# Optimization experiments

Hardware: AMD Instinct MI355X
Metric: run time of the kernel (lower is better)

## Reference

```python
"""Hybrid diffusion / flow-matching backbone layer over latent tokens with a context prefix.

One trunk layer (DEPTH of them, stacked weights) = two adaLN-modulated residual sub-layers:
  1) parallel token-mixer branches with sigmoid-gated merge (Griffin-style):
     - branch A: multi-head latent attention (DeepSeek-V3 style low-rank q / kv, decoupled
       rotary key with 2-D axial rotary over the latent grid, QK-norm); latent queries attend
       in one softmax to all latent keys + all context keys, context queries attend to context keys.
     - branch B: FNet Fourier mixing: Re(FFT2 over (positions, group channels)) per channel group,
       context and latent as separate sequences, then a linear map.
     One combined input projection feeds both branches and their gates; one output projection.
  2) expert-choice routed SwiGLU mixture of experts (16 experts, capacity factor 2), each
     sample's latent tokens (and each sample's context tokens) routed as their own set.
Inputs:  x (BATCH, SEQ, D_MODEL), c (BATCH, D_MODEL), ctx (BATCH, CTX_LEN, D_MODEL), c_ctx (D_MODEL,)
Output:  latent stream (BATCH, SEQ, D_MODEL)
"""
import jax, jax.numpy as jnp
from jax import lax

D_MODEL = 1024
BATCH = 32
SEQ = 2048
DEPTH = 1

GRID_W = 64
CTX_LEN = 256
MLA_HEADS = 8
QK_NOPE = 64
QK_ROPE = 32
QK_DIM = QK_NOPE + QK_ROPE
V_DIM = 64
Q_LORA = 384
KV_LORA = 256
ROPE_THETA = 10000.0
Q_BLOCK = 128
F_GROUPS = 4
F_GROUP_DIM = 128
D_F = F_GROUPS * F_GROUP_DIM
OFF_Q = 0
OFF_KV = OFF_Q + Q_LORA
OFF_KPE = OFF_KV + KV_LORA
OFF_F = OFF_KPE + QK_ROPE
OFF_GA = OFF_F + D_F
OFF_GB = OFF_GA + D_MODEL
N_IN = OFF_GB + D_MODEL
N_EXPERTS = 16
D_EXPERT = 512
CAPACITY_FACTOR = 2
EPS = 1e-6


def _rms(x, g):
    xf = x.astype(jnp.float32)
    y = xf * lax.rsqrt(jnp.mean(xf * xf, axis=-1, keepdims=True) + EPS)
    return (y * g.astype(jnp.float32)).astype(x.dtype)


def _modulate(h, shift, scale):
    return h * (1.0 + scale) + shift


def _axial_tables(pos_row, pos_col, dtype):
    half = QK_ROPE // 2
    n_freq = half // 2
    inv_freq = 1.0 / (ROPE_THETA ** (jnp.arange(n_freq, dtype=jnp.float32) / n_freq))

    def tab(pos):
        ang = pos.astype(jnp.float32)[:, None] * inv_freq[None, :]
        ang = jnp.concatenate([ang, ang], axis=-1)[None, :, None, :]
        return jnp.cos(ang).astype(dtype), jnp.sin(ang).astype(dtype)

    cr, sr = tab(pos_row)
    cc, scol = tab(pos_col)
    return cr, sr, cc, scol


def _rope_axis(x, cos, sin):
    x1, x2 = jnp.split(x, 2, axis=-1)
    return x * cos + jnp.concatenate([-x2, x1], axis=-1) * sin


def _rope_2d(x, tabs):
    cr, sr, cc, scol = tabs
    xr, xc = jnp.split(x, 2, axis=-1)
    return jnp.concatenate([_rope_axis(xr, cr, sr), _rope_axis(xc, cc, scol)], axis=-1)


def _mla_qkv(p, q_a_g, kv_a_g, w_q_up, w_kv_up, q_g, k_g, tabs):
    """p: combined projection (B, T, N_IN). Returns q, k (B,T,H,QK_DIM), v (B,T,H,V_DIM)."""
    B, T, _ = p.shape
    cq = _rms(p[..., OFF_Q:OFF_KV], q_a_g)
    ckv = _rms(p[..., OFF_KV:OFF_KPE], kv_a_g)
    k_pe = p[..., OFF_KPE:OFF_F]
    q = (cq @ w_q_up).reshape(B, T, MLA_HEADS, QK_DIM)
    kv = (ckv @ w_kv_up).reshape(B, T, MLA_HEADS, QK_NOPE + V_DIM)
    k_nope, v = kv[..., :QK_NOPE], kv[..., QK_NOPE:]
    k = jnp.concatenate([k_nope, jnp.broadcast_to(k_pe[:, :, None, :], (B, T, MLA_HEADS, QK_ROPE))], axis=-1)
    q = _rms(q, q_g)
    k = _rms(k, k_g)
    if tabs is not None:
        q = jnp.concatenate([q[..., :QK_NOPE], _rope_2d(q[..., QK_NOPE:], tabs)], axis=-1)
        k = jnp.concatenate([k[..., :QK_NOPE], _rope_2d(k[..., QK_NOPE:], tabs)], axis=-1)
    return q, k, v


def _attend_dense(q, k, v):
    s = jnp.einsum('bqhd,bkhd->bhqk', q, k, preferred_element_type=jnp.float32) * (QK_DIM ** -0.5)
    pr = jax.nn.softmax(s, axis=-1).astype(v.dtype)
    return jnp.einsum('bhqk,bkhd->bqhd', pr, v)


def _attend_latent(q, k_lat, v_lat, k_ctx, v_ctx):
    """Latent queries: one softmax over all latent keys + all context keys, swept in query blocks."""
    B, T, H, _ = q.shape
    k_all = jnp.concatenate([k_lat, k_ctx], axis=1)
    v_all = jnp.concatenate([v_lat, v_ctx], axis=1)
    nb = T // Q_BLOCK
    qb = jnp.moveaxis(q.reshape(B, nb, Q_BLOCK, H, QK_DIM), 1, 0)
    o = lax.map(lambda qi: _attend_dense(qi, k_all, v_all), qb)
    return jnp.moveaxis(o, 0, 1).reshape(B, T, H * V_DIM)


def _fourier(f):
    """Re(FFT2) over (positions, channels) of each channel group; f (B, T, D_F)."""
    B, T, _ = f.shape
    fg = f.reshape(B, T, F_GROUPS, F_GROUP_DIM).astype(jnp.float32)
    y = jnp.fft.fft2(fg, axes=(1, 3), norm="ortho").real
    return y.reshape(B, T, D_F).astype(f.dtype)


def _expert_choice(h, w_r, w_g, w_u, w_d):
    """Each expert picks its top-C tokens of each sample's set; h (B, T, D)."""
    B, T, D = h.shape
    cap = (CAPACITY_FACTOR * T) // N_EXPERTS
    logits = jnp.einsum('btd,de->bte', h, w_r, preferred_element_type=jnp.float32)
    aff = jax.nn.softmax(logits, axis=-1)
    gate, idx = lax.top_k(jnp.swapaxes(aff, 1, 2), cap)
    xe = jax.vmap(lambda hb, ib: hb[ib])(h, idx)
    a = jnp.einsum('becd,edf->becf', xe, w_g)
    u = jnp.einsum('becd,edf->becf', xe, w_u)
    ye = jnp.einsum('becf,efd->becd', jax.nn.silu(a) * u, w_d) * gate[..., None].astype(h.dtype)
    return jax.vmap(lambda yb, ib: jnp.zeros((T, D), yb.dtype).at[ib.reshape(-1)].add(yb.reshape(-1, D)))(ye, idx)


def _merge(p, attn_o, four_o, w_o_attn, w_fourier, w_out):
    ga = jax.nn.sigmoid(p[..., OFF_GA:OFF_GB])
    gb = jax.nn.sigmoid(p[..., OFF_GB:N_IN])
    return (ga * (attn_o @ w_o_attn) + gb * (four_o @ w_fourier)) @ w_out


def setup_inputs(seed: int = 0) -> dict:
    key = jax.random.key(seed)
    ks = jax.random.split(key, 24)
    L, D = DEPTH, D_MODEL

    def nrm(k, shape, fan_in, mult=1.0):
        return jax.random.normal(k, shape, jnp.float32) * (mult * fan_in ** -0.5)

    def gain(k, shape):
        return 1.0 + 0.02 * jax.random.normal(k, shape, jnp.float32)

    return {
        "x": jax.random.normal(ks[0], (BATCH, SEQ, D), jnp.float32),
        "c": jax.random.normal(ks[1], (BATCH, D), jnp.float32),
        "ctx": jax.random.normal(ks[2], (BATCH, CTX_LEN, D), jnp.float32),
        "c_ctx": 0.5 * jax.random.normal(ks[3], (D,), jnp.float32),
        "w_mod": nrm(ks[4], (L, D, 6 * D), D, 0.5),
        "b_mod": 0.02 * jax.random.normal(ks[5], (L, 6 * D), jnp.float32),
        "norm1_g": gain(ks[6], (L, D)),
        "w_in": nrm(ks[7], (L, D, N_IN), D),
        "q_a_norm_g": gain(ks[8], (L, Q_LORA)),
        "kv_a_norm_g": gain(ks[9], (L, KV_LORA)),
        "w_q_up": nrm(ks[10], (L, Q_LORA, MLA_HEADS * QK_DIM), Q_LORA),
        "w_kv_up": nrm(ks[11], (L, KV_LORA, MLA_HEADS * (QK_NOPE + V_DIM)), KV_LORA),
        "q_norm_g": gain(ks[12], (L, QK_DIM)),
        "k_norm_g": gain(ks[13], (L, QK_DIM)),
        "w_o_attn": nrm(ks[14], (L, MLA_HEADS * V_DIM, D), MLA_HEADS * V_DIM),
        "w_fourier": nrm(ks[15], (L, D_F, D), D_F),
        "w_out": nrm(ks[16], (L, D, D), D),
        "norm2_g": gain(ks[17], (L, D)),
        "w_router": nrm(ks[18], (L, D, N_EXPERTS), D),
        "w_e_gate": nrm(ks[19], (L, N_EXPERTS, D, D_EXPERT), D),
        "w_e_up": nrm(ks[20], (L, N_EXPERTS, D, D_EXPERT), D),
        "w_e_down": nrm(ks[21], (L, N_EXPERTS, D_EXPERT, D), D_EXPERT),
    }


def reference(x, c, ctx, c_ctx, w_mod, b_mod, norm1_g, w_in, q_a_norm_g, kv_a_norm_g,
              w_q_up, w_kv_up, q_norm_g, k_norm_g, w_o_attn, w_fourier, w_out, norm2_g,
              w_router, w_e_gate, w_e_up, w_e_down):
    T = x.shape[1]
    rows = T // GRID_W
    pos_row = jnp.repeat(jnp.arange(rows, dtype=jnp.int32), GRID_W)
    pos_col = jnp.tile(jnp.arange(GRID_W, dtype=jnp.int32), rows)
    tabs = _axial_tables(pos_row, pos_col, x.dtype)
    s_lat = jax.nn.silu(c)
    s_ctx = jax.nn.silu(c_ctx)

    for l in range(DEPTH):
        last = l == DEPTH - 1
        mod_l = (s_lat @ w_mod[l] + b_mod[l])[:, None, :]
        mod_c = s_ctx @ w_mod[l] + b_mod[l]
        sh1, sc1, g1, sh2, sc2, g2 = jnp.split(mod_l, 6, axis=-1)
        csh1, csc1, cg1, csh2, csc2, cg2 = jnp.split(mod_c, 6, axis=-1)

        h = _modulate(_rms(x, norm1_g[l]), sh1, sc1)
        hc = _modulate(_rms(ctx, norm1_g[l]), csh1, csc1)
        p = h @ w_in[l]
        pc = hc @ w_in[l]
        mla_w = (q_a_norm_g[l], kv_a_norm_g[l], w_q_up[l], w_kv_up[l], q_norm_g[l], k_norm_g[l])
        q, k, v = _mla_qkv(p, *mla_w, tabs)
        qc, kc, vc = _mla_qkv(pc, *mla_w, None)
        attn_lat = _attend_latent(q, k, v, kc, vc)
        four_lat = _fourier(p[..., OFF_F:OFF_GA])
        x = x + g1 * _merge(p, attn_lat, four_lat, w_o_attn[l], w_fourier[l], w_out[l])

        if not last:
            B = ctx.shape[0]
            attn_ctx = _attend_dense(qc, kc, vc).reshape(B, CTX_LEN, MLA_HEADS * V_DIM)
            four_ctx = _fourier(pc[..., OFF_F:OFF_GA])
            ctx = ctx + cg1 * _merge(pc, attn_ctx, four_ctx, w_o_attn[l], w_fourier[l], w_out[l])

        moe_w = (w_router[l], w_e_gate[l], w_e_up[l], w_e_down[l])
        h2 = _modulate(_rms(x, norm2_g[l]), sh2, sc2)
        x = x + g2 * _expert_choice(h2, *moe_w)
        if not last:
            hc2 = _modulate(_rms(ctx, norm2_g[l]), csh2, csc2)
            ctx = ctx + cg2 * _expert_choice(hc2, *moe_w)
    return x
```

## Files before the change

### kernel.hip

```cpp
#include <hip/hip_runtime.h>
#include <hip/hip_cooperative_groups.h>
#include <cstdio>
#include <cstring>
#include <cstdint>
namespace cg = cooperative_groups;

#define DI __device__ __forceinline__
typedef unsigned short bf16_t;
typedef short bf16x8 __attribute__((ext_vector_type(8)));
typedef float f32x16 __attribute__((ext_vector_type(16)));
#define MFMA(a, b, c) __builtin_amdgcn_mfma_f32_32x32x16_bf16((a), (b), (c), 0, 0, 0)

constexpr int NB = 32, SEQ = 2048, DM = 1024, NT = NB * SEQ, CTXL = 256, NC = NB * CTXL;
constexpr int NH = 8, QKD = 96, VD = 64, QL = 384, KVL = 256, NKEY = SEQ + CTXL;
constexpr int N_IN = 3232, NINP = 3328;
constexpr int NE = 16, DE = 512, CAP = 256;
constexpr float EPS = 1e-6f;
constexpr int LDQKV = 672, LDCKV = 288;
constexpr int NTH = 512, NWV = 8;
constexpr int SMEM_BYTES = 147456;

struct TJob {
  const float* src; bf16_t* dst; const float* scale;
  int K, ldS, n_off, n_cnt, dst_row0, mode, batch, tiles_n, tile_start, pad0;
// ... 818 lines not shown
      *(uint2*)(oda + vt * 32 + 8 * q + 4 * hh) = ou;
      uint2 ov; ov.x = pk_bf16(ob[vt][4 * q] * invb, ob[vt][4 * q + 1] * invb); ov.y = pk_bf16(ob[vt][4 * q + 2] * invb, ob[vt][4 * q + 3] * invb);
      *(uint2*)(odb + vt * 32 + 8 * q + 4 * hh) = ov;
    }
}

DI void phase4(const Params& p, char* smem) {
  const int t = tid_(), lane = t & 63, w = t >> 6, r = lane & 31, hh = lane >> 5;
  const int nDft = 64, nAlt = 4, nAtt = 128;
  const int xcd = blockIdx.x & 7, jl = blockIdx.x >> 3, nl = gridDim.x >> 3;
  for (int it = jl; it < nDft + nAlt + nAtt; it += nl) {
    if (it < nDft) {
      const int bl = it >> 4, rem = it & 15, ct = rem >> 3, kt = rem & 7, b = xcd * 4 + bl;
      const int wm = w & 3, wn = w >> 2;
      const bf16_t* Ab = p.ABt + (size_t)(b * 512 + ct * 256) * 4096;
      const bf16_t* Cb = p.posM + (size_t)kt * 128 * 2048;
      const bf16_t* Sb = p.posM + (size_t)(1152 + kt * 128) * 2048;
      f32x16 acc1[2][2], acc2[2][2];
#pragma unroll
      for (int a = 0; a < 2; ++a)
#pragma unroll
        for (int c = 0; c < 2; ++c) { acc1[a][c] = zero16(); acc2[a][c] = zero16(); }
      float dummy = 0.f;
      gemm8s3(acc1, [&](int row) { return Ab + (size_t)row * 4096; }, [&](int row) { return Cb + (size_t)row * 2048; }, 2048, smem);
      gemm8s3(acc2, [&](int row) { return Ab + (size_t)row * 4096 + 2048; }, [&](int row) { return Sb + (size_t)row * 2048; }, 2048, smem);
      const float sc = 1.f / 512.f;
#pragma unroll
      for (int tm = 0; tm < 2; ++tm)
#pragma unroll
        for (int tn = 0; tn < 2; ++tn) {
          const int kpos = kt * 128 + wn * 64 + tn * 32 + r;
          const int moff = ct * 256 + wm * 64 + tm * 32 + 4 * hh;
          if (kpos <= 1024) {
            bf16_t* d = p.four_o + (size_t)(b * SEQ + kpos) * 512 + moff;
#pragma unroll
            for (int q = 0; q < 4; ++q) {
              uint2 ou; ou.x = pk_bf16((acc1[tm][tn][4 * q] - acc2[tm][tn][4 * q]) * sc, (acc1[tm][tn][4 * q + 1] - acc2[tm][tn][4 * q + 1]) * sc);
              ou.y = pk_bf16((acc1[tm][tn][4 * q + 2] - acc2[tm][tn][4 * q + 2]) * sc, (acc1[tm][tn][4 * q + 3] - acc2[tm][tn][4 * q + 3]) * sc);
              *(uint2*)(d + 8 * q) = ou;
            }
          }
          if (kpos >= 1 && kpos <= 1023) {
            bf16_t* d = p.four_o + (size_t)(b * SEQ + 2048 - kpos) * 512 + moff;
#pragma unroll
            for (int q = 0; q < 4; ++q) {
              uint2 ou; ou.x = pk_bf16((acc1[tm][tn][4 * q] + acc2[tm][tn][4 * q]) * sc, (acc1[tm][tn][4 * q + 1] + acc2[tm][tn][4 * q + 1]) * sc);
              ou.y = pk_bf16((acc1[tm][tn][4 * q + 2] + acc2[tm][tn][4 * q + 2]) * sc, (acc1[tm][tn][4 * q + 3] + acc2[tm][tn][4 * q + 3]) * sc);
              *(uint2*)(d + 8 * q) = ou;
            }
          }
        }
    } else if (it < nDft + nAlt) {
      const int b = xcd * 4 + (it - nDft);
      const int tl_ = tid_();
      const int lane_ = tl_ & 63;
      for (int m = tl_ >> 6; m < 512; m += NWV) {
        const bf16_t* rowp = p.ABt + (size_t)(b * 512 + m) * 4096 + lane_ * 8;
        float sacc = 0.f;
#pragma unroll
        for (int i = 0; i < 4; ++i) {
          const uint4 u = *(const uint4*)(rowp + 512 * i);
          sacc += (bf_lo(u.x) - bf_hi(u.x)) + (bf_lo(u.y) - bf_hi(u.y)) + (bf_lo(u.z) - bf_hi(u.z)) + (bf_lo(u.w) - bf_hi(u.w));
        }
        sacc = wave_sum(sacc);
        if (lane_ == 0) p.four_o[(size_t)(b * SEQ + 1024) * 512 + m] = f2bf(sacc * (1.f / 512.f));
      }
    } else {
      attn_item64(p, xcd * 128 + (it - nDft - nAlt), smem);
    }
  }
}

DI void phase5(const Params& p, char* smem) {
  const int t = tid_();
  const int xcd = blockIdx.x & 7, jl = blockIdx.x >> 3, nl = gridDim.x >> 3;
  for (int L = jl; L < 256; L += nl) {
    const int tokTile = xcd * 64 + (L >> 5) * 8 + (L & 7), nt = (L >> 3) & 3;
    f32x16 acc1[2][2], acc2[2][2];
#pragma unroll
    for (int a = 0; a < 2; ++a)
#pragma unroll
      for (int c = 0; c < 2; ++c) { acc1[a][c] = zero16(); acc2[a][c] = zero16(); }
    float dummy = 0.f;
    {
      const bf16_t* Ab = p.WoT + (size_t)nt * 256 * 512; const bf16_t* Bb = p.attn_o + (size_t)tokTile * 128 * 512;
      gemm8s3(acc1, [&](int row) { return Ab + (size_t)row * 512; }, [&](int row) { return Bb + (size_t)row * 512; }, 512, smem);
    }
    {
      const bf16_t* Ab = p.WfT + (size_t)nt * 256 * 512; const bf16_t* Bb = p.four_o + (size_t)tokTile * 128 * 512;
      gemm8s3(acc2, [&](int row) { return Ab + (size_t)row * 512; }, [&](int row) { return Bb + (size_t)row * 512; }, 512, smem);
    }
    {
      char* t1 = smem; char* t2 = smem + 128 * 528;
      const int ch = t & 31, r0 = t >> 5;
      stage_tile<2, 2, 4, 2>(acc1, t1, 528, [](float v) { return v; });
      stage_tile<2, 2, 4, 2>(acc2, t2, 528, [](float v) { return v; });
      lds_sync();
#pragma unroll
      for (int hb = 0; hb < 2; ++hb) {
        uint4 gav[4], gbv[4];
#pragma unroll
        for (int i = 0; i < 4; ++i) {
          const size_t tok = (size_t)tokTile * 128 + r0 + 16 * (hb * 4 + i);
          gav[i] = *(const uint4*)(p.pg + tok * 2048 + nt * 256 + ch * 8); gbv[i] = *(const uint4*)(p.pg + tok * 2048 + 1024 + nt * 256 + ch * 8);
        }
#pragma unroll
        for (int i = 0; i < 4; ++i) {
          const int row = r0 + 16 * (hb * 4 + i);
          const size_t tok = (size_t)tokTile * 128 + row;
          const uint4 u1 = *(const uint4*)(t1 + row * 528 + ch * 16), u2 = *(const uint4*)(t2 + row * 528 + ch * 16);
          const uint4 ga = gav[i], gb = gbv[i];
          uint4 o;
          o.x = pk_bf16(bf_lo(ga.x) * bf_lo(u1.x) + bf_lo(gb.x) * bf_lo(u2.x), bf_hi(ga.x) * bf_hi(u1.x) + bf_hi(gb.x) * bf_hi(u2.x));
          o.y = pk_bf16(bf_lo(ga.y) * bf_lo(u1.y) + bf_lo(gb.y) * bf_lo(u2.y), bf_hi(ga.y) * bf_hi(u1.y) + bf_hi(gb.y) * bf_hi(u2.y));
          o.z = pk_bf16(bf_lo(ga.z) * bf_lo(u1.z) + bf_lo(gb.z) * bf_lo(u2.z), bf_hi(ga.z) * bf_hi(u1.z) + bf_hi(gb.z) * bf_hi(u2.z));
          o.w = pk_bf16(bf_lo(ga.w) * bf_lo(u1.w) + bf_lo(gb.w) * bf_lo(u2.w), bf_hi(ga.w) * bf_hi(u1.w) + bf_hi(gb.w) * bf_hi(u2.w));
          *(uint4*)(p.m + tok * DM + nt * 256 + ch * 8) = o;
        }
      }
      lds_sync();
    }
  }
}

DI void phase6(const Params& p, char* smem) {
  const int t = tid_(), lane = t & 63, w = t >> 6, r = lane & 31, hh = lane >> 5;
  const int wm = w & 1, wn = w >> 1;
  const int xcd = blockIdx.x & 7, jl = blockIdx.x >> 3, nl = gridDim.x >> 3;
  for (int L = jl; L < 128; L += nl) {
    const int tokTile = xcd * 32 + (L >> 5) * 8 + (L & 7), nt = (L >> 3) & 3;
    f32x16 acc[4][2];
#pragma unroll
    for (int a = 0; a < 4; ++a)
#pragma unroll
      for (int c = 0; c < 2; ++c) acc[a][c] = zero16();
    float dummy = 0.f;
    const bf16_t* Wb = p.WoutT + (size_t)nt * 256 * DM; const bf16_t* Mb = p.m + (size_t)tokTile * 256 * DM;
    gemm8<4, 2, 2, 4, false>(acc, [&](int row) { return Wb + (size_t)row * DM; }, [&](int row) { return Mb + (size_t)row * DM; }, DM, smem, dummy);
    const int tc_ = tid_();
    const int ch = tc_ & 63, r0 = tc_ >> 6;
    const float4 g = *(const float4*)(p.mod + (tokTile >> 3) * 6144 + 2048 + nt * 256 + ch * 4);
#pragma unroll
    for (int tn = 0; tn < 2; ++tn) {
      const size_t obase = ((size_t)tokTile * 256 + tn * 32) * DM + nt * 256 + ch * 4;
#pragma unroll
      for (int tm = 0; tm < 4; ++tm) {
        char* d = smem + (wn * 32 + r) * 1040 + (wm * 128 + tm * 32 + 4 * hh) * 4;
#pragma unroll
        for (int q = 0; q < 4; ++q) *(float4*)(d + 32 * q) = make_float4(acc[tm][tn][4 * q], acc[tm][tn][4 * q + 1], acc[tm][tn][4 * q + 2], acc[tm][tn][4 * q + 3]);
      }
      lds_sync();
#pragma unroll
      for (int hb = 0; hb < 2; ++hb) {
        float4 xv[8];
#pragma unroll
        for (int i = 0; i < 8; ++i) {
          const int row = r0 + 8 * (hb * 8 + i);
          xv[i] = *(const float4*)(p.x + obase + (size_t)((row >> 5) * 64 + (row & 31)) * DM);
        }
#pragma unroll
        for (int i = 0; i < 8; ++i) {
          const int row = r0 + 8 * (hb * 8 + i);
          const float4 a = *(const float4*)(smem + row * 1040 + ch * 16);
          uint2 ob; ob.x = pk_bf16(xv[i].x + g.x * a.x, xv[i].y + g.y * a.y); ob.y = pk_bf16(xv[i].z + g.z * a.z, xv[i].w + g.w * a.w);
          *(uint2*)(p.x1b + obase + (size_t)((row >> 5) * 64 + (row & 31)) * DM) = ob;
        }
      }
      lds_sync();
    }
  }
}

DI void phase7(const Params& p, char* smem) {
  const int t = tid_(), lane = t & 63, w = t >> 6;
  float* wr = (float*)smem;
  for (int idx = t; idx < DM * NE; idx += NTH) { const int d = idx >> 4, e = idx & 15; wr[e * DM + d] = p.w_router[idx]; }
  __syncthreads();
  const int gw = blockIdx.x * NWV + w, nw = gridDim.x * NWV;
  auto router = [&](const float4 (&v)[4], int R) {
    asm volatile("" ::: "memory");
    float a[16];
#pragma unroll
    for (int e = 0; e < 16; ++e) {
      float s = 0.f;
#pragma unroll
      for (int i = 0; i < 4; ++i) { const float4 wv = *(const float4*)(wr + e * DM + lane * 4 + 256 * i); s += v[i].x * wv.x + v[i].y * wv.y + v[i].z * wv.z + v[i].w * wv.w; }
      a[e] = s;
      if ((e & 3) == 3) __builtin_amdgcn_sched_barrier(0);
    }
    float a8[8], a4[4], a2[2], a1;
    {
      const bool up = lane & 32;
#pragma unroll
      for (int j = 0; j < 8; ++j) { const float send = up ? a[j] : a[j + 8]; const float keep = up ? a[j + 8] : a[j]; a8[j] = keep + __shfl_xor(send, 32); }
    }
    {
      const bool up = lane & 16;
#pragma unroll
      for (int j = 0; j < 4; ++j) { const float send = up ? a8[j] : a8[j + 4]; const float keep = up ? a8[j + 4] : a8[j]; a4[j] = keep + __shfl_xor(send, 16); }
    }
    {
      const bool up = lane & 8;
#pragma unroll
      for (int j = 0; j < 2; ++j) { const float send = up ? a4[j] : a4[j + 2]; const float keep = up ? a4[j + 2] : a4[j]; a2[j] = keep + __shfl_xor(send, 8); }
    }
    {
      const bool up = lane & 4;
      const float send = up ? a2[0] : a2[1]; const float keep = up ? a2[1] : a2[0]; a1 = keep + __shfl_xor(send, 4);
    }
    a1 += __shfl_xor(a1, 2);
    a1 += __shfl_xor(a1, 1);
    float mx = a1;
#pragma unroll
    for (int o = 4; o <= 32; o <<= 1) mx = fmaxf(mx, __shfl_xor(mx, o));
    const float ex = __expf(a1 - mx);
    float sm = ex;
#pragma unroll
    for (int o = 4; o <= 32; o <<= 1) sm += __shfl_xor(sm, o);
    if ((lane & 3) == 0) {
      const int e = (lane >> 2) & 15;
      p.aff[((size_t)((R >> 11) * NE + e)) * SEQ + (R & 2047)] = ex / sm;
    }
  };
  for (int R0 = gw; R0 < NT; R0 += 2 * nw) {
    const int R1 = R0 + nw;
    const bool has1 = R1 < NT;
    const bf16_t* src0 = p.x1b + (size_t)R0 * DM;
    const bf16_t* src1 = p.x1b + (size_t)(has1 ? R1 : R0) * DM;
    const float* md0 = p.mod + (R0 >> 11) * 6144;
    const float* md1 = p.mod + ((has1 ? R1 : R0) >> 11) * 6144;
    float4 v0[4], v1[4]; float s0 = 0.f, s1 = 0.f;
#pragma unroll
    for (int i = 0; i < 4; ++i) {
      const uint2 u0 = *(const uint2*)(src0 + lane * 4 + 256 * i), u1 = *(const uint2*)(src1 + lane * 4 + 256 * i);
      v0[i] = make_float4(bf_lo(u0.x), bf_hi(u0.x), bf_lo(u0.y), bf_hi(u0.y)); v1[i] = make_float4(bf_lo(u1.x), bf_hi(u1.x), bf_lo(u1.y), bf_hi(u1.y));
    }
#pragma unroll
    for (int i = 0; i < 4; ++i) { s0 += v0[i].x * v0[i].x + v0[i].y * v0[i].y + v0[i].z * v0[i].z + v0[i].w * v0[i].w; s1 += v1[i].x * v1[i].x + v1[i].y * v1[i].y + v1[i].z * v1[i].z + v1[i].w * v1[i].w; }
    s0 = wave_sum(s0); s1 = wave_sum(s1);
    const float r0 = rsqrtf(s0 * (1.f / DM) + EPS), r1 = rsqrtf(s1 * (1.f / DM) + EPS);
#pragma unroll
    for (int i = 0; i < 4; ++i) {
      const int d = lane * 4 + 256 * i;
      const float4 g = *(const float4*)(p.norm2_g + d);
      {
        const float4 sh = *(const float4*)(md0 + 3072 + d), sc = *(const float4*)(md0 + 4096 + d);
        v0[i].x = v0[i].x * r0 * g.x * (1.f + sc.x) + sh.x; v0[i].y = v0[i].y * r0 * g.y * (1.f + sc.y) + sh.y;
        v0[i].z = v0[i].z * r0 * g.z * (1.f + sc.z) + sh.z; v0[i].w = v0[i].w * r0 * g.w * (1.f + sc.w) + sh.w;
        uint2 o; o.x = pk_bf16(v0[i].x, v0[i].y); o.y = pk_bf16(v0[i].z, v0[i].w);
        *(uint2*)(p.h2 + (size_t)R0 * DM + d) = o;
      }
      if (has1) {
        const float4 sh = *(const float4*)(md1 + 3072 + d), sc = *(const float4*)(md1 + 4096 + d);
        v1[i].x = v1[i].x * r1 * g.x * (1.f + sc.x) + sh.x; v1[i].y = v1[i].y * r1 * g.y * (1.f + sc.y) + sh.y;
        v1[i].z = v1[i].z * r1 * g.z * (1.f + sc.z) + sh.z; v1[i].w = v1[i].w * r1 * g.w * (1.f + sc.w) + sh.w;
        uint2 o; o.x = pk_bf16(v1[i].x, v1[i].y); o.y = pk_bf16(v1[i].z, v1[i].w);
        *(uint2*)(p.h2 + (size_t)R1 * DM + d) = o;
      }
    }
    SB_;
    router(v0, R0);
    SB_;
    if (has1) router(v1, R1);
    SB_;
  }
}

DI void phase8(const Params& p) {
  const int t_ = tid_(); const int lane = t_ & 63, w = t_ >> 6;
  const int gw = w * gridDim.x + blockIdx.x, nw = gridDim.x * NWV;
  for (int pr = gw; pr < NB * NE; pr += nw) {
    const float* a = p.aff + (size_t)pr * SEQ;
    unsigned u[32];
#pragma unroll
    for (int q = 0; q < 32; ++q) u[q] = __float_as_uint(a[q * 64 + lane]);
    unsigned thr = 0;
    for (int bit = 30; bit >= 0; --bit) {
      const unsigned cand = thr | (1u << bit);
      int cnt = 0;
#pragma unroll
      for (int q = 0; q < 32; ++q) cnt += __popcll(__ballot(u[q] >= cand));
      if (cnt >= CAP) thr = cand;
    }
    int ngt = 0;
#pragma unroll
    for (int q = 0; q < 32; ++q) ngt += __popcll(__ballot(u[q] > thr));
    int cgt = 0, ceq = 0;
    int* io = p.idx + pr * CAP; float* go = p.gate + pr * CAP;
    int* iv = p.inv + (size_t)pr * SEQ;
#pragma unroll
    for (int q = 0; q < 32; ++q) {
      const bool gt = u[q] > thr, eq = u[q] == thr;
      const unsigned long long mg = __ballot(gt), me = __ballot(eq);
      const unsigned long long below = (1ull << lane) - 1ull;
      int myslot = -1;
      if (gt) { const int s = cgt + __popcll(mg & below); io[s] = q * 64 + lane; go[s] = __uint_as_float(u[q]); myslot = s; }
      if (eq) { const int s = ngt + ceq + __popcll(me & below); if (s < CAP) { io[s] = q * 64 + lane; go[s] = __uint_as_float(u[q]); myslot = s; } }
      iv[q * 64 + lane] = myslot;
      cgt += __popcll(mg); ceq += __popcll(me);
    }
  }
}

DI void phase9(const Params& p, char* smem) {
  const int t = tid_(), lane = t & 63, w = t >> 6, r = lane & 31, hh = lane >> 5;
  const int wm = w & 1, wn = w >> 1;
  const int xcd = blockIdx.x & 7, jl = blockIdx.x >> 3, nl = gridDim.x >> 3;
  auto decode = [&](int L, int& e, int& ft, int& b) { e = xcd * 2 + (L >> 7); const int rem = L & 127; ft = (rem >> 3) & 3; b = (rem >> 5) * 8 + (rem & 7); };
  bool pre = false;
  for (int L = jl; L < 256; L += nl) {
    int e, ft, b, eN = 0, ftN = 0, bN = 0;
    decode(L, e, ft, b);
    const int Ln = L + nl; const bool hasNext = Ln < 256;
    if (hasNext) decode(Ln, eN, ftN, bN);
    const int be = b * NE + e;
    const bf16_t* Ab = p.WguT + ((size_t)e * 1024 + ft * 256) * DM;
    const int* ib = p.idx + be * CAP;
    const bf16_t* hb = p.h2 + (size_t)b * SEQ * DM;
    const bf16_t* AbN = p.WguT + ((size_t)eN * 1024 + ftN * 256) * DM;
    const int* ibN = p.idx + (bN * NE + eN) * CAP;
    const bf16_t* hbN = p.h2 + (size_t)bN * SEQ * DM;
    f32x16 acc[4][2];
#pragma unroll
    for (int a = 0; a < 4; ++a)
#pragma unroll
      for (int c = 0; c < 2; ++c) acc[a][c] = zero16();
    float dummy = 0.f;
    gemm8x<4, 2, 2, 4, false, 2>(acc, [&](int row) { return Ab + (size_t)row * DM; }, [&](int row) { return hb + (size_t)ib[row] * DM; }, DM, smem, dummy,
                              pre, hasNext, [&](int row) { return AbN + (size_t)row * DM; }, [&](int row) { return hbN + (size_t)ibN[row] * DM; });
    pre = hasNext;
    char* tile = smem + EPI_OFF;
#pragma unroll
    for (int tn = 0; tn < 2; ++tn)
#pragma unroll
      for (int pr = 0; pr < 2; ++pr) {
        char* d = tile + (wn * 64 + tn * 32 + r) * 272 + (wm * 64 + pr * 32 + 4 * hh) * 2;
#pragma unroll
        for (int q = 0; q < 4; ++q) {
          float v[4];
#pragma unroll
          for (int j = 0; j < 4; ++j) { const float g = acc[2 * pr][tn][4 * q + j], uu = acc[2 * pr + 1][tn][4 * q + j]; v[j] = g * sigmoidf_(g) * uu; }
          uint2 ou; ou.x = pk_bf16(v[0], v[1]); ou.y = pk_bf16(v[2], v[3]);
          *(uint2*)(d + 16 * q) = ou;
        }
      }
    lds_sync();
    bf16_t* hd_ = p.hmid + (size_t)be * CAP * DE + ft * 128;
    copy_tile(tile, 272, 256, 4, [&](int row) { return hd_ + (size_t)row * DE; }, 0, 16);
  }
}

DI void phase10(const Params& p, char* smem) {
  const int xcd = blockIdx.x & 7, jl = blockIdx.x >> 3, nl = gridDim.x >> 3;
  for (int L = jl; L < 512; L += nl) {
    const int e = xcd * 2 + (L >> 8), rem = L & 255, nt = (rem >> 3) & 3, st = (rem >> 5) & 1, b = (rem >> 6) * 8 + (rem & 7);
    const int be = b * NE + e;
    const bf16_t* Hb = p.hmid + ((size_t)be * CAP + st * 128) * DE;
    const bf16_t* Wb = p.WdT + ((size_t)e * DM + nt * 256) * DE;
    f32x16 acc[2][2];
#pragma unroll
    for (int a = 0; a < 2; ++a)
#pragma unroll
      for (int c = 0; c < 2; ++c) acc[a][c] = zero16();
    gemm8s3(acc, [&](int row) { return Wb + (size_t)row * DE; }, [&](int row) { return Hb + (size_t)row * DE; }, DE, smem);
    stage_tile<2, 2, 4, 2>(acc, smem, 528, [](float v) { return v; });
    lds_sync();
    bf16_t* yb = p.Y + ((size_t)be * CAP + st * 128) * DM + nt * 256;
    copy_tile(smem, 528, 128, 5, [&](int row) { return yb + (size_t)row * DM; }, 0, 32);
    lds_sync();
  }
}

DI void phase11(const Params& p) {
  const int t_ = tid_(); const int lane = t_ & 63, w = t_ >> 6;
  const int gw = blockIdx.x * NWV + w, nw = gridDim.x * NWV;
  auto slotOf = [&](int R) { return (lane < NE && R < NT) ? p.inv[((size_t)((R >> 11) * NE + lane)) * SEQ + (R & 2047)] : -1; };
  int nslot = slotOf(gw);
  uint2 nx[4];
  {
    const bf16_t* xs = p.x1b + (size_t)(gw < NT ? gw : 0) * DM + lane * 4;
#pragma unroll
    for (int i = 0; i < 4; ++i) nx[i] = *(const uint2*)(xs + 256 * i);
  }
  for (int R = gw; R < NT; R += nw) {
    const int b = R >> 11;
    const int myslot = nslot;
    uint2 xu[4];
#pragma unroll
    for (int i = 0; i < 4; ++i) xu[i] = nx[i];
    {
      const int Rn = R + nw;
      nslot = slotOf(Rn);
      const bf16_t* xs = p.x1b + (size_t)(Rn < NT ? Rn : 0) * DM + lane * 4;
#pragma unroll
      for (int i = 0; i < 4; ++i) nx[i] = *(const uint2*)(xs + 256 * i);
    }
    unsigned long long mask = __ballot(myslot >= 0);
    float4 a[4];
#pragma unroll
    for (int i = 0; i < 4; ++i) a[i] = make_float4(0.f, 0.f, 0.f, 0.f);
    while (mask) {
      const int e = __ffsll((long long)mask) - 1; mask &= mask - 1ull;
      const int slot = __shfl(myslot, e);
      const float g = p.gate[(b * NE + e) * CAP + slot];
      const bf16_t* y = p.Y + ((size_t)(b * NE + e) * CAP + slot) * DM + lane * 4;
#pragma unroll
      for (int i = 0; i < 4; ++i) {
        const uint2 u = *(const uint2*)(y + 256 * i);
        a[i].x += g * bf_lo(u.x); a[i].y += g * bf_hi(u.x); a[i].z += g * bf_lo(u.y); a[i].w += g * bf_hi(u.y);
      }
    }
    const float* g2 = p.mod + b * 6144 + 5120;
    float* o = p.out + (size_t)R * DM;
#pragma unroll
    for (int i = 0; i < 4; ++i) {
      const int d = lane * 4 + 256 * i;
      const float4 gv = *(const float4*)(g2 + d);
      *(float4*)(o + d) = make_float4(bf_lo(xu[i].x) + gv.x * a[i].x, bf_hi(xu[i].x) + gv.y * a[i].y, bf_lo(xu[i].y) + gv.z * a[i].z, bf_hi(xu[i].y) + gv.w * a[i].w);
    }
  }
}

__global__ void __launch_bounds__(NTH, 2) mega_kernel(Params p) {
  cg::grid_group grid = cg::this_grid();
  __shared__ __attribute__((aligned(16))) char smem[SMEM_BYTES];
#ifndef REPMASK
#define REPMASK 0
#endif
#define RUNPH(k, call) for (int rep_ = 0; rep_ < (((REPMASK) >> (k)) & 1) + 1; ++rep_) { call; grid.sync(); }
  phase0a(p, smem);
  wait_mod(p);
  phase1(p);
  phase0b(p, smem);
  grid.sync();
  RUNPH(2, phase2(p, smem))
  RUNPH(3, phase3(p, smem))
  RUNPH(4, phase4(p, smem))
  RUNPH(5, phase5(p, smem))
  RUNPH(6, phase6(p, smem))
  RUNPH(7, phase7(p, smem))
  RUNPH(8, phase8(p))
  RUNPH(9, phase9(p, smem))
  RUNPH(10, phase10(p, smem))
  phase11(p);
}

static inline size_t align_up(size_t v, size_t a) { return (v + a - 1) / a * a; }

extern "C" void kernel_launch(void* const* d_in, const int* in_sizes, int n_in,
                              void* d_out, int out_size, void* d_ws, size_t ws_size,
                              hipStream_t stream) {
  static int grid_blocks = 0;
  if (!grid_blocks) {
    int dev = 0, cus = 0, per_cu = 0;
    (void)hipGetDevice(&dev);
    (void)hipDeviceGetAttribute(&cus, hipDeviceAttributeMultiprocessorCount, dev);
    (void)hipOccupancyMaxActiveBlocksPerMultiprocessor(&per_cu, mega_kernel, NTH, 0);
    if (per_cu > 1) per_cu = 1;
    if (per_cu < 1) per_cu = 1;
    grid_blocks = (cus * per_cu) & ~7;
    if (grid_blocks < 8) grid_blocks = 8;
  }
  Params p;
  memset(&p, 0, sizeof(p));
  p.x = (const float*)d_in[0]; p.c = (const float*)d_in[1]; p.ctx = (const float*)d_in[2]; p.c_ctx = (const float*)d_in[3];
  p.w_mod = (const float*)d_in[4]; p.b_mod = (const float*)d_in[5]; p.norm1_g = (const float*)d_in[6];
  const float* w_in = (const float*)d_in[7];
  const float* q_a_g = (const float*)d_in[8];
  const float* kv_a_g = (const float*)d_in[9];
  const float* w_q_up = (const float*)d_in[10];
  const float* w_kv_up = (const float*)d_in[11];
  p.q_norm_g = (const float*)d_in[12]; p.k_norm_g = (const float*)d_in[13];
  const float* w_o_attn = (const float*)d_in[14];
  const float* w_fourier = (const float*)d_in[15];
  const float* w_out = (const float*)d_in[16];
  p.norm2_g = (const float*)d_in[17]; p.w_router = (const float*)d_in[18];
  const float* w_e_gate = (const float*)d_in[19];
  const float* w_e_up = (const float*)d_in[20];
  const float* w_e_down = (const float*)d_in[21];
  p.out = (float*)d_out;

  char* base = (char*)d_ws; size_t off = 0;
  auto alloc = [&](size_t bytes) { char* q = base + off; off = align_up(off + bytes, 256); return q; };
  p.WinT = (bf16_t*)alloc((size_t)NINP * DM * 2);
  p.WqT = (bf16_t*)alloc((size_t)768 * QL * 2);
  p.WkvT = (bf16_t*)alloc((size_t)1024 * KVL * 2);
  p.WoT = (bf16_t*)alloc((size_t)DM * 512 * 2);
  p.WfT = (bf16_t*)alloc((size_t)DM * 512 * 2);
  p.WoutT = (bf16_t*)alloc((size_t)DM * DM * 2);
  p.WguT = (bf16_t*)alloc((size_t)NE * 1024 * DM * 2);
  p.WdT = (bf16_t*)alloc((size_t)NE * DM * DE * 2);
  p.chanT = (bf16_t*)alloc((size_t)256 * 128 * 2);
  p.posM = (bf16_t*)alloc((size_t)2 * 1152 * 2048 * 2);
  p.ropeTab = (float*)alloc(64 * 8 * 2 * 4);
  p.mod = (float*)alloc(33 * 6144 * 4);
  p.aff = (float*)alloc((size_t)NB * NE * SEQ * 4);
  p.gate = (float*)alloc((size_t)NB * NE * CAP * 4);
  p.idx = (int*)alloc((size_t)NB * NE * CAP * 4);
  p.inv = (int*)alloc((size_t)NB * NE * SEQ * 4);
  p.modctr = (unsigned*)alloc(256);
  p.pckv = (bf16_t*)alloc((size_t)NC * LDCKV * 2 + 4096);
  char* regA = alloc((size_t)(NT + NC) * DM * 2);
  p.h = (bf16_t*)regA; p.ABt = (bf16_t*)regA; p.h2 = (bf16_t*)regA;
  char* regB1 = alloc((size_t)NT * LDQKV * 2);
  p.pqkv = (bf16_t*)regB1; p.attn_o = (bf16_t*)regB1;
  char* regB2 = alloc((size_t)NT * 512 * 2);
  p.pf = (bf16_t*)regB2; p.four_o = (bf16_t*)regB2;
  p.x1b = (bf16_t*)regB1;
  if ((size_t)(regB2 - regB1) + (size_t)NT * 512 * 2 < (size_t)NT * DM * 2) { fprintf(stderr, "x1b does not fit\n"); return; }
  p.pg = (bf16_t*)alloc((size_t)NT * 2048 * 2);
  p.Y = p.pg;
  const size_t szQ = (size_t)NB * NH * SEQ * QKD * 2, szK = (size_t)NB * NH * NKEY * QKD * 2, szV = (size_t)NB * NH * VD * NKEY * 2;
  char* regC = alloc(szQ + szK + szV + 1024);
  p.Q = (bf16_t*)regC; p.K = (bf16_t*)(regC + align_up(szQ, 256)); p.Vt = (bf16_t*)(regC + align_up(szQ, 256) + align_up(szK, 256));
  p.m = (bf16_t*)regC; p.hmid = (bf16_t*)(regC + (size_t)NT * DM * 2);
  if (off > ws_size) { fprintf(stderr, "workspace too small: need %zu have %zu\n", off, ws_size); return; }

  int ts = 0;
  auto job = [&](int i, const float* src, bf16_t* dst, const float* scale, int K, int ldS, int n_off, int n_cnt, int dst_row0, int mode, int batch, long sbs, long dbs) {
    TJob& j = p.jobs[i];
    j.src = src; j.dst = dst; j.scale = scale; j.K = K; j.ldS = ldS; j.n_off = n_off; j.n_cnt = n_cnt; j.dst_row0 = dst_row0; j.mode = mode; j.batch = batch;
    j.tiles_n = (n_cnt + 63) / 64; j.tile_start = ts; j.src_bstride = sbs; j.dst_bstride = dbs;
    ts += batch * (K / 64) * j.tiles_n;
  };
  job(0, w_e_gate, p.WguT, nullptr, DM, DE, 0, DE, 0, 1, NE, (long)DM * DE, (long)1024 * DM);
  job(1, w_e_up, p.WguT, nullptr, DM, DE, 0, DE, 0, 2, NE, (long)DM * DE, (long)1024 * DM);
  job(2, w_e_down, p.WdT, nullptr, DE, DM, 0, DM, 0, 0, NE, (long)DE * DM, (long)DM * DE);
  job(3, w_in, p.WinT, nullptr, DM, N_IN, 0, 672, 0, 0, 1, 0, 0);
  job(4, w_in, p.WinT, nullptr, DM, N_IN, 672, 2560, 768, 0, 1, 0, 0);
  job(5, w_q_up, p.WqT, q_a_g, QL, 768, 0, 768, 0, 0, 1, 0, 0);
  job(6, w_kv_up, p.WkvT, kv_a_g, KVL, 1024, 0, 1024, 0, 0, 1, 0, 0);
  job(7, w_o_attn, p.WoT, nullptr, 512, DM, 0, DM, 0, 0, 1, 0, 0);
  job(8, w_fourier, p.WfT, nullptr, 512, DM, 0, DM, 0, 0, 1, 0, 0);
  job(9, w_out, p.WoutT, nullptr, DM, DM, 0, DM, 0, 0, 1, 0, 0);
  p.n_ttiles = ts;

  (void)hipMemsetAsync(p.modctr, 0, 256, stream);
  void* args[] = {&p};
  hipError_t e = hipLaunchCooperativeKernel((void*)mega_kernel, dim3(grid_blocks), dim3(NTH), args, 0, stream);
  if (e != hipSuccess) fprintf(stderr, "cooperative launch failed: %s (grid %d)\n", hipGetErrorString(e), grid_blocks);
}
```

Measured before the change: 3.229 ms.

## Fuse MoE gate-up and down-projection phases per expert-batch pair

```diff
diff --git a/kernel.hip b/kernel.hip
--- a/kernel.hip
+++ b/kernel.hip
@@ -1144,72 +1144,65 @@
   }
 }
 
-DI void phase9(const Params& p, char* smem) {
+DI void phase9_10(const Params& p, char* smem) {
   const int t = tid_(), lane = t & 63, w = t >> 6, r = lane & 31, hh = lane >> 5;
   const int wm = w & 1, wn = w >> 1;
   const int xcd = blockIdx.x & 7, jl = blockIdx.x >> 3, nl = gridDim.x >> 3;
-  auto decode = [&](int L, int& e, int& ft, int& b) { e = xcd * 2 + (L >> 7); const int rem = L & 127; ft = (rem >> 3) & 3; b = (rem >> 5) * 8 + (rem & 7); };
-  bool pre = false;
-  for (int L = jl; L < 256; L += nl) {
-    int e, ft, b, eN = 0, ftN = 0, bN = 0;
-    decode(L, e, ft, b);
-    const int Ln = L + nl; const bool hasNext = Ln < 256;
-    if (hasNext) decode(Ln, eN, ftN, bN);
+  for (int pi = jl; pi < 2 * NB; pi += nl) {
+    const int e = xcd * 2 + pi / NB, b = pi % NB;
     const int be = b * NE + e;
-    const bf16_t* Ab = p.WguT + ((size_t)e * 1024 + ft * 256) * DM;
     const int* ib = p.idx + be * CAP;
     const bf16_t* hb = p.h2 + (size_t)b * SEQ * DM;
-    const bf16_t* AbN = p.WguT + ((size_t)eN * 1024 + ftN * 256) * DM;
-    const int* ibN = p.idx + (bN * NE + eN) * CAP;
-    const bf16_t* hbN = p.h2 + (size_t)bN * SEQ * DM;
-    f32x16 acc[4][2];
-#pragma unroll
-    for (int a = 0; a < 4; ++a)
-#pragma unroll
-      for (int c = 0; c < 2; ++c) acc[a][c] = zero16();
-    float dummy = 0.f;
-    gemm8x<4, 2, 2, 4, false, 2>(acc, [&](int row) { return Ab + (size_t)row * DM; }, [&](int row) { return hb + (size_t)ib[row] * DM; }, DM, smem, dummy,
-                              pre, hasNext, [&](int row) { return AbN + (size_t)row * DM; }, [&](int row) { return hbN + (size_t)ibN[row] * DM; });
-    pre = hasNext;
-    char* tile = smem + EPI_OFF;
-#pragma unroll
-    for (int tn = 0; tn < 2; ++tn)
-#pragma unroll
-      for (int pr = 0; pr < 2; ++pr) {
-        char* d = tile + (wn * 64 + tn * 32 + r) * 272 + (wm * 64 + pr * 32 + 4 * hh) * 2;
-#pragma unroll
-        for (int q = 0; q < 4; ++q) {
-          float v[4];
-#pragma unroll
-          for (int j = 0; j < 4; ++j) { const float g = acc[2 * pr][tn][4 * q + j], uu = acc[2 * pr + 1][tn][4 * q + j]; v[j] = g * sigmoidf_(g) * uu; }
-          uint2 ou; ou.x = pk_bf16(v[0], v[1]); ou.y = pk_bf16(v[2], v[3]);
-          *(uint2*)(d + 16 * q) = ou;
-        }
-      }
-    lds_sync();
-    bf16_t* hd_ = p.hmid + (size_t)be * CAP * DE + ft * 128;
-    copy_tile(tile, 272, 256, 4, [&](int row) { return hd_ + (size_t)row * DE; }, 0, 16);
-  }
-}
-
-DI void phase10(const Params& p, char* smem) {
-  const int xcd = blockIdx.x & 7, jl = blockIdx.x >> 3, nl = gridDim.x >> 3;
-  for (int L = jl; L < 512; L += nl) {
-    const int e = xcd * 2 + (L >> 8), rem = L & 255, nt = (rem >> 3) & 3, st = (rem >> 5) & 1, b = (rem >> 6) * 8 + (rem & 7);
-    const int be = b * NE + e;
-    const bf16_t* Hb = p.hmid + ((size_t)be * CAP + st * 128) * DE;
-    const bf16_t* Wb = p.WdT + ((size_t)e * DM + nt * 256) * DE;
-    f32x16 acc[2][2];
-#pragma unroll
-    for (int a = 0; a < 2; ++a)
-#pragma unroll
-      for (int c = 0; c < 2; ++c) acc[a][c] = zero16();
-    gemm8s3(acc, [&](int row) { return Wb + (size_t)row * DE; }, [&](int row) { return Hb + (size_t)row * DE; }, DE, smem);
-    stage_tile<2, 2, 4, 2>(acc, smem, 528, [](float v) { return v; });
-    lds_sync();
-    bf16_t* yb = p.Y + ((size_t)be * CAP + st * 128) * DM + nt * 256;
-    copy_tile(smem, 528, 128, 5, [&](int row) { return yb + (size_t)row * DM; }, 0, 32);
-    lds_sync();
+    bool pre = false;
+    for (int ft = 0; ft < 4; ++ft) {
+      const bool hasNext = ft < 3;
+      const bf16_t* Ab = p.WguT + ((size_t)e * 1024 + ft * 256) * DM;
+      const bf16_t* AbN = Ab + (size_t)256 * DM;
+      f32x16 acc[4][2];
+#pragma unroll
+      for (int a = 0; a < 4; ++a)
+#pragma unroll
+        for (int c = 0; c < 2; ++c) acc[a][c] = zero16();
+      float dummy = 0.f;
+      gemm8x<4, 2, 2, 4, false, 2>(acc, [&](int row) { return Ab + (size_t)row * DM; }, [&](int row) { return hb + (size_t)ib[row] * DM; }, DM, smem, dummy,
+                                   pre, hasNext, [&](int row) { return AbN + (size_t)row * DM; }, [&](int row) { return hb + (size_t)ib[row] * DM; });
+      pre = hasNext;
+      char* tile = smem + EPI_OFF;
+#pragma unroll
+      for (int tn = 0; tn < 2; ++tn)
+#pragma unroll
+        for (int pr = 0; pr < 2; ++pr) {
+          char* d = tile + (wn * 64 + tn * 32 + r) * 272 + (wm * 64 + pr * 32 + 4 * hh) * 2;
+#pragma unroll
+          for (int q = 0; q < 4; ++q) {
+            float v[4];
+#pragma unroll
+            for (int j = 0; j < 4; ++j) { const float g = acc[2 * pr][tn][4 * q + j], uu = acc[2 * pr + 1][tn][4 * q + j]; v[j] = g * sigmoidf_(g) * uu; }
+            uint2 ou; ou.x = pk_bf16(v[0], v[1]); ou.y = pk_bf16(v[2], v[3]);
+            *(uint2*)(d + 16 * q) = ou;
+          }
+        }
+      lds_sync();
+      bf16_t* hd_ = p.hmid + (size_t)be * CAP * DE + ft * 128;
+      copy_tile(tile, 272, 256, 4, [&](int row) { return hd_ + (size_t)row * DE; }, 0, 16);
+    }
+    __syncthreads();
+    for (int it2 = 0; it2 < 8; ++it2) {
+      const int nt = it2 >> 1, st = it2 & 1;
+      const bf16_t* Hb = p.hmid + ((size_t)be * CAP + st * 128) * DE;
+      const bf16_t* Wb = p.WdT + ((size_t)e * DM + nt * 256) * DE;
+      f32x16 acc[2][2];
+#pragma unroll
+      for (int a = 0; a < 2; ++a)
+#pragma unroll
+        for (int c = 0; c < 2; ++c) acc[a][c] = zero16();
+      gemm8s3(acc, [&](int row) { return Wb + (size_t)row * DE; }, [&](int row) { return Hb + (size_t)row * DE; }, DE, smem);
+      stage_tile<2, 2, 4, 2>(acc, smem, 528, [](float v) { return v; });
+      lds_sync();
+      bf16_t* yb = p.Y + ((size_t)be * CAP + st * 128) * DM + nt * 256;
+      copy_tile(smem, 528, 128, 5, [&](int row) { return yb + (size_t)row * DM; }, 0, 32);
+      lds_sync();
+    }
   }
 }
 
@@ -1282,8 +1275,8 @@
   RUNPH(6, phase6(p, smem))
   RUNPH(7, phase7(p, smem))
   RUNPH(8, phase8(p))
-  RUNPH(9, phase9(p, smem))
-  RUNPH(10, phase10(p, smem))
+  phase9_10(p, smem);
+  grid.sync();
   phase11(p);
 }
 
```

Result: no change. 3.204 ms (-0.8%).
